# Performance work log

Hardware: AMD Instinct MI355X
Metric: run time of the kernel (lower is better)

## Reference

```python
"""Hybrid parallel-head-group diffusion backbone: 4 layers over latent tokens with an un-noised context prefix.

Inputs:  x (BATCH, SEQ, D_MODEL) noisy latent tokens on a flattened grid (row = t // GRID_W, col = t % GRID_W),
         c (BATCH, D_MODEL) per-sample conditioning vector, ctx (BATCH, CTX_LEN, D_MODEL) context tokens,
         c_ctx (D_MODEL,) learned constant modulation vector for context tokens, plus per-layer weights stacked on DEPTH.
Output:  latent stream (BATCH, SEQ, D_MODEL).
Each layer: adaLN-modulated pre-RMSNorm -> one combined input projection split into three head groups
(GQA with QK-norm + 2-D axial rotary | multi-head latent attention | multi-scale pooling mixer) ->
concatenation -> one output projection -> gated residual; then adaLN-modulated squared-ReLU MLP -> gated residual.
"""
import jax, jax.numpy as jnp
from jax import lax
import numpy as np

D_MODEL = 1024
BATCH = 8
SEQ = 8192
DEPTH = 4

GRID_W = 64
CTX_LEN = 256
Q_BLOCK = 128
ROPE_THETA = 10000.0
NORM_EPS = 1e-6

GQA_HEADS = 6
GQA_KV_HEADS = 2
GQA_GROUP = GQA_HEADS // GQA_KV_HEADS
HEAD_DIM = 64
MLA_HEADS = 6
MLA_NOPE = 64
MLA_ROPE = 32
MLA_QK = MLA_NOPE + MLA_ROPE
MLA_V = 64
MLA_Q_RANK = 256
MLA_KV_RANK = 128
POOL_WINDOWS = (2, 4, 8, 16)
POOL_GROUPS = len(POOL_WINDOWS)
POOL_GROUP_DIM = 64
POOL_WIDTH = POOL_GROUPS * POOL_GROUP_DIM

MIX_WIDTH = GQA_HEADS * HEAD_DIM + MLA_HEADS * MLA_V + POOL_WIDTH
IN_SIZES = (GQA_HEADS * HEAD_DIM, GQA_KV_HEADS * HEAD_DIM, GQA_KV_HEADS * HEAD_DIM,
            MLA_Q_RANK, MLA_KV_RANK, MLA_ROPE, POOL_WIDTH)
IN_WIDTH = sum(IN_SIZES)
D_FF = 4 * D_MODEL
N_MOD = 6


def rms_norm(x, g):
    xf = x.astype(jnp.float32)
    y = xf * lax.rsqrt(jnp.mean(xf * xf, axis=-1, keepdims=True) + NORM_EPS)
    return (y * g.astype(jnp.float32)).astype(x.dtype)


def modulate(h, shift, scale):
    return h * (1.0 + scale) + shift


def axial_rope_tables(length, rot_dim):
    rows = length // GRID_W
    row = jnp.repeat(jnp.arange(rows, dtype=jnp.float32), GRID_W)
    col = jnp.tile(jnp.arange(GRID_W, dtype=jnp.float32), rows)
    n = rot_dim // 4
    inv = ROPE_THETA ** (-jnp.arange(n, dtype=jnp.float32) / n)
    ang = jnp.concatenate([row[:, None] * inv, col[:, None] * inv], axis=-1)
    return jnp.cos(ang)[:, None, :], jnp.sin(ang)[:, None, :]


def apply_rope(x, cos, sin):
    half = x.shape[-1] // 2
    xf = x.astype(jnp.float32)
    x1, x2 = xf[..., :half], xf[..., half:]
    return jnp.concatenate([x1 * cos - x2 * sin, x1 * sin + x2 * cos], axis=-1).astype(x.dtype)


def attention(q, k, v, scale):
    b, hk, g, lq, dk = q.shape
    nb = lq // Q_BLOCK
    qb = jnp.moveaxis(q.reshape(b, hk, g, nb, Q_BLOCK, dk), 3, 0)

    def one_block(qi):
        s = jnp.einsum('bhgqd,bhkd->bhgqk', qi, k, preferred_element_type=jnp.float32) * scale
        p = jax.nn.softmax(s, axis=-1)
        return jnp.einsum('bhgqk,bhkd->bhgqd', p.astype(v.dtype), v)

    ob = lax.map(one_block, qb)
    return jnp.moveaxis(ob, 0, 3).reshape(b, hk, g, lq, v.shape[-1])


def merge_heads(o):
    b, hk, g, l, d = o.shape
    return o.transpose(0, 3, 1, 2, 4).reshape(b, l, hk * g * d)


def mixer_inputs(h, w_in, g_q_gqa, g_k_gqa, g_cq, g_ckv, w_uq, w_ukv, g_q_mla, g_k_mla, rope):
    """Combined input projection and per-group transforms. rope = None for context tokens."""
    b, l, _ = h.shape
    u = h @ w_in
    offs = np.cumsum(IN_SIZES)[:-1].tolist()
    u_q, u_k, u_v, u_cq, u_ckv, u_kr, pool_in = jnp.split(u, offs, axis=-1)
    qg = rms_norm(u_q.reshape(b, l, GQA_HEADS, HEAD_DIM), g_q_gqa)
    kg = rms_norm(u_k.reshape(b, l, GQA_KV_HEADS, HEAD_DIM), g_k_gqa)
    vg = u_v.reshape(b, l, GQA_KV_HEADS, HEAD_DIM)
    qm = (rms_norm(u_cq, g_cq) @ w_uq).reshape(b, l, MLA_HEADS, MLA_QK)
    kv = (rms_norm(u_ckv, g_ckv) @ w_ukv).reshape(b, l, MLA_HEADS, MLA_NOPE + MLA_V)
    k_rope = jnp.broadcast_to(u_kr[:, :, None, :], (b, l, MLA_HEADS, MLA_ROPE))
    km = jnp.concatenate([kv[..., :MLA_NOPE], k_rope], axis=-1)
    vm = kv[..., MLA_NOPE:]
    qm = rms_norm(qm, g_q_mla)
    km = rms_norm(km, g_k_mla)
    if rope is not None:
        cos_g, sin_g, cos_m, sin_m = rope
        qg = apply_rope(qg, cos_g, sin_g)
        kg = apply_rope(kg, cos_g, sin_g)
        qm = jnp.concatenate([qm[..., :MLA_NOPE], apply_rope(qm[..., MLA_NOPE:], cos_m, sin_m)], axis=-1)
        km = jnp.concatenate([km[..., :MLA_NOPE], apply_rope(km[..., MLA_NOPE:], cos_m, sin_m)], axis=-1)
    qg = qg.reshape(b, l, GQA_KV_HEADS, GQA_GROUP, HEAD_DIM).transpose(0, 2, 3, 1, 4)
    kg = kg.transpose(0, 2, 1, 3)
    vg = vg.transpose(0, 2, 1, 3)
    qm = qm.transpose(0, 2, 1, 3)[:, :, None]
    km = km.transpose(0, 2, 1, 3)
    vm = vm.transpose(0, 2, 1, 3)
    return qg, kg, vg, qm, km, vm, pool_in


def multiscale_pool(u, w_pool, ls_pool):
    b, l, _ = u.shape
    uf = u.astype(jnp.float32)
    cs = jnp.concatenate([jnp.zeros((b, 1, POOL_WIDTH), jnp.float32), jnp.cumsum(uf, axis=1)], axis=1)
    t = jnp.arange(l)
    outs = []
    for gi, w in enumerate(POOL_WINDOWS):
        lo = jnp.maximum(t - w // 2, 0)
        hi = jnp.minimum(t + w // 2, l)
        csg = cs[..., gi * POOL_GROUP_DIM:(gi + 1) * POOL_GROUP_DIM]
        s = jnp.take(csg, hi, axis=1) - jnp.take(csg, lo, axis=1)
        mean = s / (hi - lo).astype(jnp.float32)[None, :, None]
        outs.append(mean - uf[..., gi * POOL_GROUP_DIM:(gi + 1) * POOL_GROUP_DIM])
    y = jnp.stack(outs, axis=2).astype(u.dtype)
    y = jnp.einsum('blgc,gcd->blgd', y, w_pool).reshape(b, l, POOL_WIDTH)
    return y * ls_pool


def token_mix(qg, kg, vg, qm, km, vm, pool_in, w_pool, ls_pool, w_out):
    og = attention(qg, kg, vg, HEAD_DIM ** -0.5)
    om = attention(qm, km, vm, MLA_QK ** -0.5)
    op = multiscale_pool(pool_in, w_pool, ls_pool)
    return jnp.concatenate([merge_heads(og), merge_heads(om), op], axis=-1) @ w_out


def sq_relu_mlp(h, w1, w2):
    return jnp.square(jax.nn.relu(h @ w1)) @ w2


def setup_inputs(seed: int = 0) -> dict:
    key = jax.random.key(seed)
    ks = jax.random.split(key, 24)
    f32 = jnp.float32

    def dense(k, shape, fan_in, s=1.0):
        return jax.random.normal(k, shape, f32) * (s * fan_in ** -0.5)

    def gain(k, shape):
        return 1.0 + 0.1 * jax.random.normal(k, shape, f32)

    return {
        "x": jax.random.normal(ks[0], (BATCH, SEQ, D_MODEL), f32),
        "c": jax.random.normal(ks[1], (BATCH, D_MODEL), f32),
        "ctx": jax.random.normal(ks[2], (BATCH, CTX_LEN, D_MODEL), f32),
        "c_ctx": jax.random.normal(ks[3], (D_MODEL,), f32),
        "w_mod": dense(ks[4], (DEPTH, D_MODEL, N_MOD * D_MODEL), D_MODEL, 0.5),
        "b_mod": 0.02 * jax.random.normal(ks[5], (DEPTH, N_MOD * D_MODEL), f32),
        "g_norm1": gain(ks[6], (DEPTH, D_MODEL)),
        "g_norm2": gain(ks[7], (DEPTH, D_MODEL)),
        "w_in": dense(ks[8], (DEPTH, D_MODEL, IN_WIDTH), D_MODEL),
        "g_q_gqa": gain(ks[9], (DEPTH, HEAD_DIM)),
        "g_k_gqa": gain(ks[10], (DEPTH, HEAD_DIM)),
        "g_cq": gain(ks[11], (DEPTH, MLA_Q_RANK)),
        "g_ckv": gain(ks[12], (DEPTH, MLA_KV_RANK)),
        "w_uq": dense(ks[13], (DEPTH, MLA_Q_RANK, MLA_HEADS * MLA_QK), MLA_Q_RANK),
        "w_ukv": dense(ks[14], (DEPTH, MLA_KV_RANK, MLA_HEADS * (MLA_NOPE + MLA_V)), MLA_KV_RANK),
        "g_q_mla": gain(ks[15], (DEPTH, MLA_QK)),
        "g_k_mla": gain(ks[16], (DEPTH, MLA_QK)),
        "w_pool": dense(ks[17], (DEPTH, POOL_GROUPS, POOL_GROUP_DIM, POOL_GROUP_DIM), POOL_GROUP_DIM),
        "ls_pool": gain(ks[18], (DEPTH, POOL_WIDTH)),
        "w_out": dense(ks[19], (DEPTH, MIX_WIDTH, D_MODEL), MIX_WIDTH),
        "w_mlp1": dense(ks[20], (DEPTH, D_MODEL, D_FF), D_MODEL),
        "w_mlp2": dense(ks[21], (DEPTH, D_FF, D_MODEL), D_FF),
    }


def reference(x, c, ctx, c_ctx, w_mod, b_mod, g_norm1, g_norm2, w_in, g_q_gqa, g_k_gqa, g_cq, g_ckv,
              w_uq, w_ukv, g_q_mla, g_k_mla, w_pool, ls_pool, w_out, w_mlp1, w_mlp2):
    length = x.shape[1]
    cos_g, sin_g = axial_rope_tables(length, HEAD_DIM)
    cos_m, sin_m = axial_rope_tables(length, MLA_ROPE)
    rope = (cos_g.astype(x.dtype), sin_g.astype(x.dtype), cos_m.astype(x.dtype), sin_m.astype(x.dtype))
    x_lat, x_ctx = x, ctx
    for i in range(DEPTH):
        last = i == DEPTH - 1
        mod_lat = (jax.nn.silu(c) @ w_mod[i] + b_mod[i])[:, None, :]
        mod_ctx = (jax.nn.silu(c_ctx) @ w_mod[i] + b_mod[i])[None, None, :]
        sh1, sc1, gt1, sh2, sc2, gt2 = jnp.split(mod_lat, N_MOD, axis=-1)
        csh1, csc1, cgt1, csh2, csc2, cgt2 = jnp.split(mod_ctx, N_MOD, axis=-1)
        layer_w = (w_in[i], g_q_gqa[i], g_k_gqa[i], g_cq[i], g_ckv[i], w_uq[i], w_ukv[i], g_q_mla[i], g_k_mla[i])
        hc = modulate(rms_norm(x_ctx, g_norm1[i]), csh1, csc1)
        qg_c, kg_c, vg_c, qm_c, km_c, vm_c, pool_c = mixer_inputs(hc, *layer_w, None)
        h = modulate(rms_norm(x_lat, g_norm1[i]), sh1, sc1)
        qg, kg, vg, qm, km, vm, pool_l = mixer_inputs(h, *layer_w, rope)
        mix = token_mix(qg, jnp.concatenate([kg_c, kg], axis=2), jnp.concatenate([vg_c, vg], axis=2),
                        qm, jnp.concatenate([km_c, km], axis=2), jnp.concatenate([vm_c, vm], axis=2),
                        pool_l, w_pool[i], ls_pool[i], w_out[i])
        x_lat = x_lat + gt1 * mix
        x_lat = x_lat + gt2 * sq_relu_mlp(modulate(rms_norm(x_lat, g_norm2[i]), sh2, sc2), w_mlp1[i], w_mlp2[i])
        if not last:
            mix_c = token_mix(qg_c, kg_c, vg_c, qm_c, km_c, vm_c, pool_c, w_pool[i], ls_pool[i], w_out[i])
            x_ctx = x_ctx + cgt1 * mix_c
            x_ctx = x_ctx + cgt2 * sq_relu_mlp(modulate(rms_norm(x_ctx, g_norm2[i]), csh2, csc2),
                                               w_mlp1[i], w_mlp2[i])
    return x_lat
```

## Files before the change

### kernel.hip

```cpp
#include <hip/hip_runtime.h>
#include <hip/hip_cooperative_groups.h>
#include <cstdio>
#include <cstdint>
namespace cg = cooperative_groups;
namespace pg8 {
#define PG8_LAS __attribute__((address_space(3)))
typedef unsigned short bf16_t;
typedef short bf16x8 __attribute__((ext_vector_type(8)));
typedef float f32x4 __attribute__((ext_vector_type(4)));
typedef unsigned u32x4 __attribute__((ext_vector_type(4)));
constexpr int BM = 256, BK = 64, HALF = 128, HTB = HALF * BK * 2  , STAGE_BYTES = 8 * HTB, NXCD = 8, WGM = 8;

__host__ __device__ __forceinline__ int lds_byte(int r, int c) { const int st = (r >> 4) * 2 + (c >> 5), rr = r & 15, cc = c & 31, ob = rr * 64 + cc * 2; return st * 1024 + (ob ^ (((ob >> 9) & 1) << 5)); }
__host__ __device__ __forceinline__ void stage_rc(int b, int& R, int& C) { const int st = b / 1024, sb = b % 1024, swz = sb ^ (((sb >> 9) & 1) << 5); R = (st >> 1) * 16 + swz / 64; C = (st & 1) * 32 + (swz % 64) / 2; }
__host__ __device__ __forceinline__ int perm32(int rho) { const int n = rho >> 4, i = rho & 15; return 8 * (i >> 2) + 4 * n + (i & 3); }

struct Unit { int pm, pn, ks; };
struct Gemm { const bf16_t* A; const bf16_t* Bt; int M, N, K, ld; };

struct StaticOrder {
    int nM, nN, nwg, G, c, skipctx;
    __host__ __device__ void init(int M, int N, int G_, int c_, int skipctx_ = 0) { nM = M / BM; if (skipctx_) nM -= nM / 33; nN = N / BM; nwg = nM * nN; G = G_; c = c_; skipctx = skipctx_; }
    __host__ __device__ bool next(int i, Unit& u) const {
        const long L = (long)i * G + c; if (L >= nwg) return false;
// ... 243 lines not shown
constexpr size_t OFF_U = OFF_R;
constexpr size_t OFF_QMRAW = OFF_U, OFF_KVRAW = OFF_U + 768 * COLB;
constexpr size_t OFF_CQN = OFF_U + 1536 * COLB;
constexpr size_t OFF_CKVN = OFF_CQN + 256 * COLB;
constexpr size_t OFF_Y = OFF_CKVN + 128 * COLB;
constexpr size_t OFF_KR = OFF_Y + 256 * COLB;
constexpr size_t OFF_QG = OFF_KR + 32 * COLB;
constexpr size_t OFF_KG = OFF_QG + 384 * COLB;
constexpr size_t OFF_VTG = OFF_KG + 128 * COLB;
constexpr size_t OFF_QM = OFF_VTG + 128 * COLB;
constexpr size_t OFF_KM = OFF_QM + 576 * COLB;
constexpr size_t OFF_VTM = OFF_KM + 576 * COLB;
constexpr size_t OFF_MIX = OFF_VTM + 384 * COLB;
constexpr size_t OFF_REND = OFF_MIX + 1024 * COLB;
constexpr size_t OFF_A1 = OFF_R;
constexpr size_t WS_NEED = (OFF_REND > OFF_A1 + 4096 * COLB) ? OFF_REND : OFF_A1 + 4096 * COLB;
static_assert(OFF_MODP + 4 * DEPTH * 9 * NMOD * 4 <= OFF_ROPEG, "ws map");
static_assert(OFF_A1 + 4096 * COLB <= OFF_REND + 1, "A1 inside R");

struct Params {
    const float *x, *c, *ctx, *c_ctx, *w_mod, *b_mod, *g_norm1, *g_norm2, *w_in, *g_q_gqa, *g_k_gqa, *g_cq, *g_ckv, *w_uq, *w_ukv, *g_q_mla, *g_k_mla, *w_pool, *ls_pool, *w_out, *w_mlp1, *w_mlp2;
    float* out; unsigned char* ws;
};

__device__ __forceinline__ float bf2f(unsigned short h) { return __uint_as_float((unsigned)h << 16); }
__device__ __forceinline__ void unpack8(const u32x4 w, float (&v)[8]) {
    v[0] = __uint_as_float(w.x << 16); v[1] = __uint_as_float(w.x & 0xffff0000u); v[2] = __uint_as_float(w.y << 16); v[3] = __uint_as_float(w.y & 0xffff0000u);
    v[4] = __uint_as_float(w.z << 16); v[5] = __uint_as_float(w.z & 0xffff0000u); v[6] = __uint_as_float(w.w << 16); v[7] = __uint_as_float(w.w & 0xffff0000u);
}
__device__ __forceinline__ void unpack4(const u32x2 w, float (&v)[4]) {
    v[0] = __uint_as_float(w.x << 16); v[1] = __uint_as_float(w.x & 0xffff0000u); v[2] = __uint_as_float(w.y << 16); v[3] = __uint_as_float(w.y & 0xffff0000u);
}
__device__ __forceinline__ u32x4 pack8(const float (&v)[8]) { u32x4 w; w.x = pk2(v[0], v[1]); w.y = pk2(v[2], v[3]); w.z = pk2(v[4], v[5]); w.w = pk2(v[6], v[7]); return w; }
template <int M> __device__ __forceinline__ float swz_xor(float v) { return __int_as_float(__builtin_amdgcn_ds_swizzle(__float_as_int(v), (M << 10) | 0x1f)); }
__device__ __forceinline__ float xhalf_add(float v) { auto rr = __builtin_amdgcn_permlane32_swap(__float_as_uint(v), __float_as_uint(v), false, false); return __uint_as_float(rr[0]) + __uint_as_float(rr[1]); }
__device__ __forceinline__ float xhalf_max(float v) { auto rr = __builtin_amdgcn_permlane32_swap(__float_as_uint(v), __float_as_uint(v), false, false); return fmaxf(__uint_as_float(rr[0]), __uint_as_float(rr[1])); }
__device__ __forceinline__ float wave_sum(float v) {
    v += swz_xor<1>(v); v += swz_xor<2>(v); v += swz_xor<4>(v); v += swz_xor<8>(v); v += swz_xor<16>(v);
    return xhalf_add(v);
}
__device__ __forceinline__ int perm16(int p) { return (p & ~12) | ((p & 4) << 1) | ((p & 8) >> 1); }

__device__ __forceinline__ void transpose_item(const float* W, int K, int N, bf16_t* WT, LAS float* scr, int item, int lane) {
    const int nblk = N / 32, kb = item / nblk, nb = item % nblk, k0 = 64 * kb, n0 = 32 * nb;
#pragma unroll 8
    for (int i = 0; i < 32; ++i) { const int kk = 2 * i + (lane >> 5); scr[kk * 33 + (lane & 31)] = W[(size_t)(k0 + kk) * N + n0 + (lane & 31)]; }
    asm volatile("s_waitcnt lgkmcnt(0)" ::: "memory");
    const int c = lane & 7;
#pragma unroll
    for (int j = 0; j < 4; ++j) { const int n = (lane >> 3) + 8 * j; const LAS float* s = scr + (8 * c) * 33 + n;
        u32x4 o; o.x = pk2(s[0 * 33], s[1 * 33]); o.y = pk2(s[2 * 33], s[3 * 33]); o.z = pk2(s[4 * 33], s[5 * 33]); o.w = pk2(s[6 * 33], s[7 * 33]);
        *(u32x4*)(WT + (size_t)(n0 + n) * K + k0 + 8 * c) = o; }
    asm volatile("s_waitcnt lgkmcnt(0)" ::: "memory");
}

__device__ __forceinline__ void phase_prologue(const Params& p, LAS unsigned char* lds, int G) {
    const int tid = threadIdx.x, lane = tid & 63, wid = tid >> 6;
    const int gw = blockIdx.x * NWAVES + wid, ngw = G * NWAVES;
    const int gt = blockIdx.x * NTHREADS + tid, ngt = G * NTHREADS;
    unsigned char* ws = p.ws;
    LAS float* sv = (LAS float*)(lds + 71680);
    for (int i = tid; i < 9 * DM; i += NTHREADS) { const float v = (i < 8 * DM) ? p.c[i] : p.c_ctx[i - 8 * DM]; sv[i] = v / (1.f + __expf(-v)); }
    __syncthreads();
    {
        float* modp = (float*)(ws + OFF_MODP);
        for (int it = gt; it < DEPTH * 4 * NMOD; it += ngt) {
            const int n = it % NMOD, ks = (it / NMOD) & 3, l = it / (4 * NMOD);
            const float* w = p.w_mod + ((size_t)l * DM + ks * 256) * NMOD + n;
            float acc[9];
#pragma unroll
            for (int j = 0; j < 9; ++j) acc[j] = 0.f;
#pragma unroll 2
            for (int k = 0; k < 256; k += 4) {
                const float w0 = w[(size_t)k * NMOD], w1 = w[(size_t)(k + 1) * NMOD], w2 = w[(size_t)(k + 2) * NMOD], w3 = w[(size_t)(k + 3) * NMOD];
#pragma unroll
                for (int j = 0; j < 9; ++j) { const f32x4 s = *(const LAS f32x4*)(sv + j * DM + ks * 256 + k); acc[j] += s.x * w0 + s.y * w1 + s.z * w2 + s.w * w3; }
            }
#pragma unroll
            for (int j = 0; j < 9; ++j) modp[(((size_t)ks * DEPTH + l) * 9 + j) * NMOD + n] = acc[j];
        }
    }
    {
        LAS float* scr = (LAS float*)(lds + wid * 8704);
        constexpr int I_IN = 16 * 41, I_UQ = 4 * 18, I_UKV = 2 * 24, I_OUT = 12 * 32  , I_1 = 16 * 128, I_2 = 64 * 32, I_L = I_IN + I_UQ + I_UKV + I_OUT + I_1 + I_2;
        for (int it = gw; it < DEPTH * I_L; it += ngw) {
            const int l = it / I_L; int r = it - l * I_L;
            if (r < I_IN) { transpose_item(p.w_in + (size_t)l * DM * 1312, DM, 1312, (bf16_t*)(ws + OFF_WIN) + (size_t)l * UW * DM, scr, r, lane); continue; } r -= I_IN;
            if (r < I_UQ) { transpose_item(p.w_uq + (size_t)l * 256 * 576, 256, 576, (bf16_t*)(ws + OFF_WUQ) + (size_t)l * 768 * 256, scr, r, lane); continue; } r -= I_UQ;
            if (r < I_UKV) { transpose_item(p.w_ukv + (size_t)l * 128 * 768, 128, 768, (bf16_t*)(ws + OFF_WUKV) + (size_t)l * 768 * 128, scr, r, lane); continue; } r -= I_UKV;
            if (r < I_OUT) { transpose_item(p.w_out + (size_t)l * DM * DM, DM, DM, (bf16_t*)(ws + OFF_WOUT) + (size_t)l * DM * DM, scr, r, lane); continue; } r -= I_OUT;
            if (r < I_1) { transpose_item(p.w_mlp1 + (size_t)l * DM * DFF, DM, DFF, (bf16_t*)(ws + OFF_W1) + (size_t)l * DFF * DM, scr, r, lane); continue; } r -= I_1;
            transpose_item(p.w_mlp2 + (size_t)l * DFF * DM, DFF, DM, (bf16_t*)(ws + OFF_W2) + (size_t)l * DM * DFF, scr, r, lane);
        }
    }
    {
        const u32x4 z = {0u, 0u, 0u, 0u};
        constexpr int ZIN = 224 * DM / 8, ZUQ = 192 * 256 / 8;
        for (int it = gt; it < DEPTH * (ZIN + ZUQ); it += ngt) {
            const int l = it / (ZIN + ZUQ), r = it - l * (ZIN + ZUQ);
            if (r < ZIN) *(u32x4*)((bf16_t*)(ws + OFF_WIN) + (size_t)l * UW * DM + (size_t)1312 * DM + (size_t)r * 8) = z;
            else *(u32x4*)((bf16_t*)(ws + OFF_WUQ) + (size_t)l * 768 * 256 + (size_t)576 * 256 + (size_t)(r - ZIN) * 8) = z;
        }
    }
    {
        for (int it = gt; it < DEPTH * DM * 256; it += ngt) {
            const int kk = it & 255, n = (it >> 8) & (DM - 1), l = it >> 18;
            const int g = kk >> 6, cc = kk & 63;
            const float* wp = p.w_pool + (((size_t)l * 4 + g) * 64 + cc) * 64;
            const float* ls = p.ls_pool + l * 256 + g * 64;
            const float* wo = p.w_out + ((size_t)l * DM + 768 + g * 64) * DM + n;
            float acc = 0.f;
#pragma unroll 16
            for (int d = 0; d < 64; ++d) acc += (wp[d] * ls[d]) * wo[(size_t)d * DM];
            ((bf16_t*)(ws + OFF_WOUT))[((size_t)l * DM + n) * DM + 768 + kk] = (bf16_t)(pk2(acc, 0.f) & 0xffffu);
        }
    }
    {
        float* tg = (float*)(ws + OFF_ROPEG); float* tm = (float*)(ws + OFF_ROPEM);
        for (int it = gt; it < LSEQ * 48; it += ngt) {
            const int t = it / 48, j = it - t * 48;
            const int row = t >> 6, col = t & 63;
            double pos, e;
            if (j < 32) { pos = (j < 16) ? (double)row : (double)col; e = (double)(j & 15) / 16.0; }
            else { const int jj = j - 32; pos = (jj < 8) ? (double)row : (double)col; e = (double)(jj & 7) / 8.0; }
            const float inv = (float)exp2(-e * 13.287712379549449);
            const float angf = (float)pos * inv;
            const double a = (double)angf;
            const double kk = rint(a * 0.15915494309189535);
            const float rr = (float)(a - kk * 6.283185307179586);
            const float cs = __cosf(rr), sn = __sinf(rr);
            if (j < 32) { tg[t * 64 + j] = cs; tg[t * 64 + 32 + j] = sn; }
            else { tm[t * 32 + (j - 32)] = cs; tm[t * 32 + 16 + (j - 32)] = sn; }
        }
    }
}

__device__ __forceinline__ void phase_modfinal(const Params& p, int G) {
    const int gt = blockIdx.x * NTHREADS + threadIdx.x, ngt = G * NTHREADS;
    const float* modp = (const float*)(p.ws + OFF_MODP); float* mod = (float*)(p.ws + OFF_MOD);
    constexpr int TOT = DEPTH * 9 * NMOD;
    for (int it = gt; it < TOT; it += ngt) {
        const int n = it % NMOD, l = it / (9 * NMOD);
        mod[it] = p.b_mod[l * NMOD + n] + ((modp[it] + modp[TOT + it]) + (modp[2 * TOT + it] + modp[3 * TOT + it]));
    }
}

__device__ __forceinline__ f32x4 ldg4(const float* p) { return *(const f32x4*)p; }
__device__ __forceinline__ void phase_norm(const float* lat, const float* ctx, const float* g, const float* mod, int shoff, int scoff, bf16_t* H, int gw, int ngw, int lane) {
    constexpr int R = 3;
    f32x4 gg[4];
#pragma unroll
    for (int j = 0; j < 4; ++j) gg[j] = ldg4(g + 4 * (lane + 64 * j));
    for (int gi = gw; gi < NR / R; gi += ngw) {
        const int r0 = gi * R;
        f32x4 v[R][4]; const float* md[R];
#pragma unroll
        for (int q = 0; q < R; ++q) {
            const int r = r0 + q, b = r / LTOT, pp = r - b * LTOT;
            const float* xr;
            if (pp < LCTX) { xr = ctx + ((size_t)b * LCTX + pp) * DM; md[q] = mod + 8 * NMOD; }
            else { xr = lat + ((size_t)b * LSEQ + (pp - LCTX)) * DM; md[q] = mod + b * NMOD; }
#pragma unroll
            for (int j = 0; j < 4; ++j) v[q][j] = ((const f32x4*)xr)[lane + 64 * j];
        }
        f32x4 sh[R][4], sc[R][4];
#pragma unroll
        for (int q = 0; q < R; ++q)
#pragma unroll
            for (int j = 0; j < 4; ++j) { const int col = 4 * (lane + 64 * j); sh[q][j] = ldg4(md[q] + shoff + col); sc[q][j] = ldg4(md[q] + scoff + col); }
#pragma unroll
        for (int q = 0; q < R; ++q) {
            float ss = 0.f;
#pragma unroll
            for (int j = 0; j < 4; ++j) ss += (v[q][j].x * v[q][j].x + v[q][j].y * v[q][j].y) + (v[q][j].z * v[q][j].z + v[q][j].w * v[q][j].w);
            ss = wave_sum(ss);
            const float rstd = 1.0f / sqrtf(ss * (1.0f / DM) + EPS);
#pragma unroll
            for (int j = 0; j < 4; ++j) {
                const int col = 4 * (lane + 64 * j);
                const f32x4 y = (v[q][j] * rstd) * gg[j] * (sc[q][j] + 1.0f) + sh[q][j];
                u32x2 w; w.x = pk2(y.x, y.y); w.y = pk2(y.z, y.w);
                *(u32x2*)(H + (size_t)(r0 + q) * DM + col) = w;
            }
        }
    }
}

__device__ __forceinline__ void phase_prep1(const Params& p, int layer, int gw, int ngw, int lane) {
    constexpr int R = 2;
    unsigned char* ws = p.ws;
    const bf16_t* U = (const bf16_t*)(ws + OFF_U);
    bf16_t* Qg = (bf16_t*)(ws + OFF_QG); bf16_t* Kg = (bf16_t*)(ws + OFF_KG); bf16_t* Vg = (bf16_t*)(ws + OFF_VTG);
    bf16_t* CQn = (bf16_t*)(ws + OFF_CQN); bf16_t* CKVn = (bf16_t*)(ws + OFF_CKVN); bf16_t* KR = (bf16_t*)(ws + OFF_KR); bf16_t* Y = (bf16_t*)(ws + OFF_MIX) + 768;
    const float* tabg = (const float*)(ws + OFF_ROPEG);
    const int ch = (lane + 16) & 63;
    float g1[8], g2[8];
    {
        const float* gv = ((lane < 48) ? p.g_q_gqa : p.g_k_gqa) + layer * 64 + 8 * (lane & 7);
        const f32x4 a = ldg4(gv), b = ldg4(gv + 4);
        g1[0] = a.x; g1[1] = a.y; g1[2] = a.z; g1[3] = a.w; g1[4] = b.x; g1[5] = b.y; g1[6] = b.z; g1[7] = b.w;
        const float* gw2 = (ch < 16) ? (p.g_cq + layer * 256) : (ch < 48) ? (p.g_cq + layer * 256 + 8 * (ch - 16)) : (p.g_ckv + layer * 128 + 8 * (ch - 48));
        const f32x4 c = ldg4(gw2), d = ldg4(gw2 + 4);
        g2[0] = c.x; g2[1] = c.y; g2[2] = c.z; g2[3] = c.w; g2[4] = d.x; g2[5] = d.y; g2[6] = d.z; g2[7] = d.w;
    }
    const int gi_ = lane >> 4, half = 1 << gi_;
    for (int gidx = gw; gidx < NR / R; gidx += ngw) {
        const int r0 = gidx * R;
        u32x4 w1[R], w2[R], wk[R]; u32x2 wp[R], nb[R][16]; f32x4 rc[R][2], rs[R][2];
        bool isctx[R]; int lo[R], hi[R];
#pragma unroll
        for (int q = 0; q < R; ++q) {
            const int r = r0 + q, b = r / LTOT, pp = r - b * LTOT;
            isctx[q] = pp < LCTX; const int t = isctx[q] ? 0 : pp - LCTX;
            const bf16_t* u = U + (size_t)r * UW;
            w1[q] = *(const u32x4*)(u + 8 * lane);
            w2[q] = *(const u32x4*)(u + 512 + 8 * ch);
            wk[q] = *(const u32x4*)(u + 1024 + 8 * (lane & 3));
            wp[q] = *(const u32x2*)(u + 1056 + 4 * lane);
            const int tt = isctx[q] ? pp : t, len = isctx[q] ? LCTX : LSEQ;
            lo[q] = max(tt - half, 0); hi[q] = min(tt + half, len);
#pragma unroll
            for (int jj = 0; jj < 16; ++jj) {
                const int j = tt + jj - 8;
                nb[q][jj] = (u32x2){0u, 0u};
                if (j >= lo[q] && j < hi[q]) nb[q][jj] = *(const u32x2*)(u + (ptrdiff_t)(jj - 8) * UW + 1056 + 4 * lane);
            }
            const float* tb = tabg + (size_t)t * 64 + 8 * (lane & 3);
            rc[q][0] = ldg4(tb); rc[q][1] = ldg4(tb + 4); rs[q][0] = ldg4(tb + 32); rs[q][1] = ldg4(tb + 36);
        }
#pragma unroll
        for (int q = 0; q < R; ++q) {
            const int r = r0 + q;
            {
                float v[8]; unpack8(w1[q], v);
                float ss = 0.f;
#pragma unroll
                for (int i = 0; i < 8; ++i) ss += v[i] * v[i];
                ss += swz_xor<1>(ss); ss += swz_xor<2>(ss); ss += swz_xor<4>(ss);
                const float rstd = 1.0f / sqrtf(ss * (1.0f / 64.0f) + EPS);
#pragma unroll
                for (int i = 0; i < 8; ++i) v[i] = v[i] * rstd * g1[i];
                const float cs[8] = {rc[q][0].x, rc[q][0].y, rc[q][0].z, rc[q][0].w, rc[q][1].x, rc[q][1].y, rc[q][1].z, rc[q][1].w};
                const float sn[8] = {rs[q][0].x, rs[q][0].y, rs[q][0].z, rs[q][0].w, rs[q][1].x, rs[q][1].y, rs[q][1].z, rs[q][1].w};
                float o[8];
#pragma unroll
                for (int i = 0; i < 8; ++i) {
                    const float pr = swz_xor<4>(v[i]);
                    if (isctx[q]) o[i] = v[i];
                    else o[i] = ((lane & 7) < 4) ? (v[i] * cs[i] - pr * sn[i]) : (pr * sn[i] + v[i] * cs[i]);
                }
                if (lane < 48) {
#pragma unroll
                    for (int i = 0; i < 8; ++i) o[i] *= QSCALE_G;
                    *(u32x4*)(Qg + (size_t)r * 384 + 8 * lane) = pack8(o);
                } else *(u32x4*)(Kg + (size_t)r * 128 + 8 * (lane - 48)) = pack8(o);
            }
            {
                float v[8]; unpack8(w2[q], v);
                float ss = 0.f;
#pragma unroll
                for (int i = 0; i < 8; ++i) ss += v[i] * v[i];
                ss += swz_xor<1>(ss); ss += swz_xor<2>(ss); ss += swz_xor<4>(ss); ss += swz_xor<8>(ss);
                const float ss2 = ss + swz_xor<16>(ss);
                if (ch < 16) {
                    *(u32x4*)(Vg + (size_t)r * 128 + 8 * ch) = w2[q];
                } else if (ch < 48) {
                    const float rstd = 1.0f / sqrtf(ss2 * (1.0f / 256.0f) + EPS);
#pragma unroll
                    for (int i = 0; i < 8; ++i) v[i] = v[i] * rstd * g2[i];
                    *(u32x4*)(CQn + (size_t)r * 256 + 8 * (ch - 16)) = pack8(v);
                } else {
                    const float rstd = 1.0f / sqrtf(ss * (1.0f / 128.0f) + EPS);
#pragma unroll
                    for (int i = 0; i < 8; ++i) v[i] = v[i] * rstd * g2[i];
                    *(u32x4*)(CKVn + (size_t)r * 128 + 8 * (ch - 48)) = pack8(v);
                }
            }
            if (lane < 4) *(u32x4*)(KR + (size_t)r * 32 + 8 * lane) = wk[q];
            {
                float v[4]; unpack4(wp[q], v);
                float s[4] = {0.f, 0.f, 0.f, 0.f};
#pragma unroll
                for (int jj = 0; jj < 16; ++jj) { float nv[4]; unpack4(nb[q][jj], nv);
#pragma unroll
                    for (int i = 0; i < 4; ++i) s[i] += nv[i]; }
                const float inv = 1.0f / (float)(hi[q] - lo[q]);
                u32x2 w; w.x = pk2(s[0] * inv - v[0], s[1] * inv - v[1]); w.y = pk2(s[2] * inv - v[2], s[3] * inv - v[3]);
                *(u32x2*)(Y + (size_t)r * 1024 + 4 * lane) = w;
            }
        }
    }
}

__device__ __forceinline__ void phase_prep2(const Params& p, int layer, int gw, int ngw, int lane) {
    constexpr int R = 3;
    unsigned char* ws = p.ws;
    const bf16_t* QMraw = (const bf16_t*)(ws + OFF_QMRAW); const bf16_t* KVraw = (const bf16_t*)(ws + OFF_KVRAW); const bf16_t* KR = (const bf16_t*)(ws + OFF_KR);
    bf16_t* Qm = (bf16_t*)(ws + OFF_QM); bf16_t* Km = (bf16_t*)(ws + OFF_KM);
    const float* tabm = (const float*)(ws + OFF_ROPEM);
    const int h = (lane < 48) ? (lane >> 3) : 5, j8 = lane & 7; const bool act = lane < 48;
    float gn[2][8], gr[2][4];
#pragma unroll
    for (int which = 0; which < 2; ++which) {
        const float* gv = (which == 0 ? p.g_q_mla : p.g_k_mla) + layer * 96;
        const f32x4 a = ldg4(gv + 8 * j8), b = ldg4(gv + 8 * j8 + 4), c = ldg4(gv + 64 + 4 * j8);
        gn[which][0] = a.x; gn[which][1] = a.y; gn[which][2] = a.z; gn[which][3] = a.w; gn[which][4] = b.x; gn[which][5] = b.y; gn[which][6] = b.z; gn[which][7] = b.w;
        gr[which][0] = c.x; gr[which][1] = c.y; gr[which][2] = c.z; gr[which][3] = c.w;
    }
    for (int gidx = gw; gidx < NR / R; gidx += ngw) {
        const int r0 = gidx * R;
        u32x4 wn[R][2]; u32x2 wr[R][2]; f32x4 rc[R], rs[R]; bool isctx[R];
#pragma unroll
        for (int q = 0; q < R; ++q) {
            const int r = r0 + q, b = r / LTOT, pp = r - b * LTOT;
            isctx[q] = pp < LCTX; const int t = isctx[q] ? 0 : pp - LCTX;
            wn[q][0] = *(const u32x4*)(QMraw + (size_t)r * 768 + h * 96 + 8 * j8); wr[q][0] = *(const u32x2*)(QMraw + (size_t)r * 768 + h * 96 + 64 + 4 * j8);
            wn[q][1] = *(const u32x4*)(KVraw + (size_t)r * 768 + h * 128 + 8 * j8); wr[q][1] = *(const u32x2*)(KR + (size_t)r * 32 + 4 * j8);
            const float* tb = tabm + (size_t)t * 32 + 4 * (j8 & 3);
            rc[q] = ldg4(tb); rs[q] = ldg4(tb + 16);
        }
#pragma unroll
        for (int q = 0; q < R; ++q) {
            const int r = r0 + q;
            const float cs[4] = {rc[q].x, rc[q].y, rc[q].z, rc[q].w}, sn[4] = {rs[q].x, rs[q].y, rs[q].z, rs[q].w};
#pragma unroll
            for (int which = 0; which < 2; ++which) {
                float vn[8], vr[4]; unpack8(wn[q][which], vn); unpack4(wr[q][which], vr);
                float ss = 0.f;
#pragma unroll
                for (int i = 0; i < 8; ++i) ss += vn[i] * vn[i];
#pragma unroll
                for (int i = 0; i < 4; ++i) ss += vr[i] * vr[i];
                ss += swz_xor<1>(ss); ss += swz_xor<2>(ss); ss += swz_xor<4>(ss);
                const float rstd = 1.0f / sqrtf(ss * (1.0f / 96.0f) + EPS);
                const float qs = which == 0 ? QSCALE_M : 1.0f;
#pragma unroll
                for (int i = 0; i < 8; ++i) vn[i] = vn[i] * rstd * gn[which][i] * qs;
#pragma unroll
                for (int i = 0; i < 4; ++i) vr[i] = vr[i] * rstd * gr[which][i];
                float o[4];
#pragma unroll
                for (int i = 0; i < 4; ++i) {
                    const float pr = swz_xor<4>(vr[i]);
                    if (isctx[q]) o[i] = vr[i];
                    else o[i] = (j8 < 4) ? (vr[i] * cs[i] - pr * sn[i]) : (pr * sn[i] + vr[i] * cs[i]);
                    o[i] *= qs;
                }
                if (act) {
                    bf16_t* dst = (which == 0 ? Qm : Km) + (size_t)r * 576 + h * 96;
                    *(u32x4*)(dst + 8 * j8) = pack8(vn);
                    u32x2 w; w.x = pk2(o[0], o[1]); w.y = pk2(o[2], o[3]);
                    *(u32x2*)(dst + 64 + 4 * j8) = w;
                }
            }
        }
    }
}

typedef short s16x4 __attribute__((ext_vector_type(4)));
__device__ __forceinline__ s16x4 vtr(LAS unsigned char* p) { return __builtin_bit_cast(s16x4, __builtin_amdgcn_ds_read_tr16_b64_v4i16((LAS s16x4*)p)); }
constexpr float ATT_BMAX = 56.0f;
template <int DK> struct AttnCtx {
    static constexpr int KSTR = DK * 2 + 16, VSTR = 192, NDS = DK / 16, KCH = DK / 8, KBUF = 64 * 208, VBUF = 64 * 192;
};
template <int DK, int PAR, bool HASNEXT, bool LDK, bool LDV, bool STK>
__device__ __forceinline__ void attn_step(LAS unsigned char* lds, f32x16& C0, f32x16& C1, f32x16& N0, f32x16& N1, f32x16& o0, f32x16& o1, float& l,
                                          const bf16x8 (&qf)[DK / 16], const bf16_t* kg0, const bf16_t* kg1, const bf16_t* vg, size_t kstep, size_t vstep, int t,
                                          bool has1, int kl0, int kl1, int vl, int aoffk, int aoffv,
                                          u32x4& ldk0, u32x4& ldk1, u32x4& ldv, const u32x4& stk0, const u32x4& stk1, const u32x4& stv) {
    using A = AttnCtx<DK>;
    LAS unsigned char* Kb = lds + ((PAR ^ 1) * A::KBUF);
    LAS unsigned char* Vb = lds + 2 * A::KBUF + PAR * A::VBUF;
    __builtin_amdgcn_s_setprio(1);
    if (LDK) { ldk0 = *(const u32x4*)(kg0 + (size_t)(t + 3) * kstep); if (has1) ldk1 = *(const u32x4*)(kg1 + (size_t)(t + 3) * kstep); }
    if (LDV) ldv = *(const u32x4*)(vg + (size_t)(t + 2) * vstep);
    bf16x8 kf[A::NDS][2];
    if (HASNEXT) {
#pragma unroll
        for (int ds = 0; ds < A::NDS; ++ds) {
            kf[ds][0] = *(const LAS bf16x8*)(Kb + aoffk + ds * 32);
            kf[ds][1] = *(const LAS bf16x8*)(Kb + aoffk + 32 * A::KSTR + ds * 32);
        }
    }
    s16x4 vlo[4][2], vhi[4][2];
#pragma unroll
    for (int j = 0; j < 2; ++j) {
        vlo[j][0] = vtr(Vb + aoffv + j * 16 * A::VSTR); vhi[j][0] = vtr(Vb + aoffv + (j * 16 + 8) * A::VSTR);
        vlo[j][1] = vtr(Vb + aoffv + j * 16 * A::VSTR + 64); vhi[j][1] = vtr(Vb + aoffv + (j * 16 + 8) * A::VSTR + 64);
    }
    if (HASNEXT) {
        f32x16 z;
#pragma unroll
        for (int i = 0; i < 16; ++i) z[i] = 0.f;
#pragma unroll
        for (int ds = 0; ds < A::NDS; ++ds) {
            N0 = __builtin_amdgcn_mfma_f32_32x32x16_bf16(kf[ds][0], qf[ds], ds == 0 ? z : N0, 0, 0, 0);
            N1 = __builtin_amdgcn_mfma_f32_32x32x16_bf16(kf[ds][1], qf[ds], ds == 0 ? z : N1, 0, 0, 0);
        }
    }
#pragma unroll
// ... 288 lines not shown
        __builtin_amdgcn_s_waitcnt(0);
        unsigned nloc = b.st[0], nx = b.st[1];
        if (nloc == 0u) { xcd_barrier_complete(bar, b.x, nloc, nx); b.st[0] = nloc; b.st[1] = nx; }
        const unsigned old = xb_add(&bar[XB_XSUB(b.x)], 1u);
        const unsigned gen = old / nloc;
        if (old + 1u == (gen + 1u) * nloc) {
            __builtin_amdgcn_fence(__ATOMIC_RELEASE, "agent");
            asm volatile("s_waitcnt vmcnt(0)" ::: "memory");
            const unsigned og = xb_add(&bar[XB_TOP], 1u);
            const unsigned tg = og / nx;
            if (og + 1u == (tg + 1u) * nx) xb_add(&bar[XB_TOPGEN], 1u);
            else XB_SPIN(xb_ld(&bar[XB_TOPGEN]) == tg, bar);
            __builtin_amdgcn_fence(__ATOMIC_ACQUIRE, "agent");
            xb_add(&bar[XB_XGEN(b.x)], 1u);
            asm volatile("s_waitcnt vmcnt(0)" ::: "memory");
        } else {
            XB_SPIN(xb_ld(&bar[XB_XGEN(b.x)]) == gen, bar);
            __builtin_amdgcn_fence(__ATOMIC_ACQUIRE, "agent");
            asm volatile("s_waitcnt vmcnt(0)" ::: "memory");
        }
    }
    __syncthreads();
}

__global__ void __launch_bounds__(NTHREADS, 2) mega_fwd(Params p) {
    extern __shared__ __attribute__((aligned(16))) unsigned char lds_raw[];
    LAS unsigned char* lds = (LAS unsigned char*)lds_raw;
    cg::grid_group grid = cg::this_grid();
    const int G = gridDim.x;
    const int ngw = G * NWAVES;
#define FRESH_IDS() int tid = threadIdx.x; asm volatile("" : "+v"(tid)); const int lane = tid & 63, gw = blockIdx.x * NWAVES + (tid >> 6)
    unsigned char* ws = p.ws;
    float* xctx = (float*)(ws + OFF_XCTX);
    const float* modall = (const float*)(ws + OFF_MOD);
    bf16_t* H = (bf16_t*)(ws + OFF_H);

#ifndef NO_PRO
    if (threadIdx.x < 2) ((LAS unsigned*)(lds + 131072))[threadIdx.x] = 0u;
    __syncthreads();
    (void)xcd_barrier_post((unsigned*)(ws + OFF_BAR), (volatile LAS unsigned*)(lds + 131072));
#define GSYNC() do { XcdBarrier b_; b_.bar = (unsigned*)(p.ws + OFF_BAR); b_.x = xb_xcc_id(); b_.st = (volatile LAS unsigned*)(lds + 131072); xcd_barrier(b_); } while (0)
    phase_prologue(p, lds, G);
#endif
    if (p.ws == nullptr) grid.sync();
    GSYNC();
    phase_modfinal(p, G);
    GSYNC();

    for (int layer = 0; layer < DEPTH; ++layer) {
        const float* mod = modall + (size_t)layer * 9 * NMOD;
        const float* src_lat = layer == 0 ? p.x : p.out;
        const float* src_ctx = layer == 0 ? p.ctx : xctx;
        { FRESH_IDS(); phase_norm(src_lat, src_ctx, p.g_norm1 + layer * DM, mod, 0, DM, H, gw, ngw, lane); }
        GSYNC();
#ifndef NO_G1
        {
            pg8::Gemm g{H, (const bf16_t*)(ws + OFF_WIN) + (size_t)layer * UW * DM, NR, UW, DM};
            pg8::StaticOrder S; S.init(NR, UW, G, (int)blockIdx.x);
            pg8::EpiBf16<0> E{(bf16_t*)(ws + OFF_U), UW, 0, nullptr, 1312};
            pg8::gemm_phase<pg8::EpiBf16<0>, pg8::StaticOrder, true, true>(lds, g, S, E);
        }
#endif
        GSYNC();
#ifndef NO_PREP
        { FRESH_IDS(); phase_prep1(p, layer, gw, ngw, lane); }
#endif
        GSYNC();
#ifndef NO_G2
        {
            pg8::Gemm g{(const bf16_t*)(ws + OFF_CQN), (const bf16_t*)(ws + OFF_WUQ) + (size_t)layer * 768 * 256, NR, 768, 256};
            pg8::StaticOrder S; S.init(NR, 768, G, (int)blockIdx.x);
            pg8::EpiBf16<0> E{(bf16_t*)(ws + OFF_QMRAW), 768, 0, nullptr, 576};
            pg8::gemm_phase<pg8::EpiBf16<0>, pg8::StaticOrder, true, true>(lds, g, S, E);
        }
#endif
#ifndef NO_G3
        {
            pg8::Gemm g{(const bf16_t*)(ws + OFF_CKVN), (const bf16_t*)(ws + OFF_WUKV) + (size_t)layer * 768 * 128, NR, 768, 128};
            pg8::StaticOrder S; S.init(NR, 768, G, (int)blockIdx.x);
            pg8::EpiBf16<0> E{(bf16_t*)(ws + OFF_KVRAW), 768, 0, nullptr, 768};
            pg8::gemm_phase<pg8::EpiBf16<0>, pg8::StaticOrder, true, true>(lds, g, S, E);
        }
#endif
        GSYNC();
#ifndef NO_PREP
        { FRESH_IDS(); phase_prep2(p, layer, gw, ngw, lane); }
#endif
        GSYNC();
#ifndef NO_ATTN
        phase_attn(p, lds, G, layer != DEPTH - 1, layer);
#endif
        GSYNC();
#ifndef NO_G5
        {
            pg8::Gemm g{(const bf16_t*)(ws + OFF_MIX), (const bf16_t*)(ws + OFF_WOUT) + (size_t)layer * DM * DM, NR, DM, DM};
            pg8::StaticOrder S; S.init(NR, DM, G, (int)blockIdx.x, layer == DEPTH - 1);
            pg8::EpiResid E{src_lat, src_ctx, p.out, xctx, mod + 2 * DM};
            pg8::gemm_phase<pg8::EpiResid, pg8::StaticOrder, true, true>(lds, g, S, E);
        }
#endif
        GSYNC();
        { FRESH_IDS(); phase_norm(p.out, xctx, p.g_norm2 + layer * DM, mod, 3 * DM, 4 * DM, H, gw, ngw, lane); }
        GSYNC();
#ifndef NO_G6
        {
            pg8::Gemm g{H, (const bf16_t*)(ws + OFF_W1) + (size_t)layer * DFF * DM, NR, DFF, DM};
            pg8::StaticOrder S; S.init(NR, DFF, G, (int)blockIdx.x, layer == DEPTH - 1);
            pg8::EpiBf16<2> E{(bf16_t*)(ws + OFF_A1), DFF, 0, nullptr, DFF};
            pg8::gemm_phase<pg8::EpiBf16<2>, pg8::StaticOrder, true, true>(lds, g, S, E);
        }
#endif
        GSYNC();
#ifndef NO_G7
        {
            pg8::Gemm g{(const bf16_t*)(ws + OFF_A1), (const bf16_t*)(ws + OFF_W2) + (size_t)layer * DM * DFF, NR, DM, DFF};
            pg8::StaticOrder S; S.init(NR, DM, G, (int)blockIdx.x, layer == DEPTH - 1);
            pg8::EpiResid E{p.out, xctx, p.out, xctx, mod + 5 * DM};
            pg8::gemm_phase<pg8::EpiResid, pg8::StaticOrder, true, true>(lds, g, S, E);
        }
#endif
        GSYNC();
    }
}

extern "C" void kernel_launch(void* const* d_in, const int* in_sizes, int n_in, void* d_out, int out_size, void* d_ws, size_t ws_size, hipStream_t stream) {
    static int grid_blocks = 0;
    if (grid_blocks == 0) {
        if (n_in != 22 || ws_size < WS_NEED) { fprintf(stderr, "kernel_launch: need 22 inputs and %zu bytes of workspace; got %d inputs, %zu bytes\n", (size_t)WS_NEED, n_in, ws_size); grid_blocks = -1; return; }
        int dev = 0, cus = 0, per_cu = 0;
        hipGetDevice(&dev);
        hipDeviceGetAttribute(&cus, hipDeviceAttributeMultiprocessorCount, dev);
        hipFuncSetAttribute((const void*)mega_fwd, hipFuncAttributeMaxDynamicSharedMemorySize, LDS_BYTES);
        hipOccupancyMaxActiveBlocksPerMultiprocessor(&per_cu, (const void*)mega_fwd, NTHREADS, LDS_BYTES);
        if (per_cu < 1) per_cu = 1;
        (void)hipGetLastError();
        grid_blocks = cus * per_cu;
        if (grid_blocks > 256) grid_blocks = 256;
    }
    if (grid_blocks < 0) return;
    Params p{};
    p.x = (const float*)d_in[0]; p.c = (const float*)d_in[1]; p.ctx = (const float*)d_in[2]; p.c_ctx = (const float*)d_in[3];
    p.w_mod = (const float*)d_in[4]; p.b_mod = (const float*)d_in[5]; p.g_norm1 = (const float*)d_in[6]; p.g_norm2 = (const float*)d_in[7];
    p.w_in = (const float*)d_in[8]; p.g_q_gqa = (const float*)d_in[9]; p.g_k_gqa = (const float*)d_in[10]; p.g_cq = (const float*)d_in[11]; p.g_ckv = (const float*)d_in[12];
    p.w_uq = (const float*)d_in[13]; p.w_ukv = (const float*)d_in[14]; p.g_q_mla = (const float*)d_in[15]; p.g_k_mla = (const float*)d_in[16];
    p.w_pool = (const float*)d_in[17]; p.ls_pool = (const float*)d_in[18]; p.w_out = (const float*)d_in[19]; p.w_mlp1 = (const float*)d_in[20]; p.w_mlp2 = (const float*)d_in[21];
    p.out = (float*)d_out; p.ws = (unsigned char*)d_ws;
    (void)hipMemsetAsync((unsigned char*)d_ws + OFF_BAR, 0, XCD_BAR_WORDS * 4, stream);
    void* args[] = {&p};
    hipError_t e = hipLaunchCooperativeKernel((const void*)mega_fwd, dim3(grid_blocks), dim3(NTHREADS), args, LDS_BYTES, stream);
    if (e != hipSuccess) fprintf(stderr, "cooperative launch failed: %s (grid %d)\n", hipGetErrorString(e), grid_blocks);
}
```

Measured before the change: 16.01 ms.

## Unfold pool projection from output weight into separate block-diagonal GEMM

Stops folding the pooling projection and layer scale into the output-projection weights. It builds a block-diagonal 256x256 pool weight and runs an extra GEMM that turns the pooled Y buffer into the pool columns of the mix buffer. The output projection now transposes the full w_out instead. The precompute loop that multiplied w_pool by w_out per element goes away, but each layer gains a GEMM over all rows. Several activation loads are also switched to nontemporal loads to reduce cache pollution.

```diff
diff --git a/kernel.hip b/kernel.hip
--- a/kernel.hip
+++ b/kernel.hip
@@ -349,7 +349,7 @@
     }
     {
         LAS float* scr = (LAS float*)(lds + wid * 8704);
-        constexpr int I_IN = 16 * 41, I_UQ = 4 * 18, I_UKV = 2 * 24, I_OUT = 12 * 32  , I_1 = 16 * 128, I_2 = 64 * 32, I_L = I_IN + I_UQ + I_UKV + I_OUT + I_1 + I_2;
+        constexpr int I_IN = 16 * 41, I_UQ = 4 * 18, I_UKV = 2 * 24, I_OUT = 16 * 32, I_1 = 16 * 128, I_2 = 64 * 32, I_L = I_IN + I_UQ + I_UKV + I_OUT + I_1 + I_2;
         for (int it = gw; it < DEPTH * I_L; it += ngw) {
             const int l = it / I_L; int r = it - l * I_L;
             if (r < I_IN) { transpose_item(p.w_in + (size_t)l * DM * 1312, DM, 1312, (bf16_t*)(ws + OFF_WIN) + (size_t)l * UW * DM, scr, r, lane); continue; } r -= I_IN;
@@ -370,16 +370,12 @@
         }
     }
     {
-        for (int it = gt; it < DEPTH * DM * 256; it += ngt) {
-            const int kk = it & 255, n = (it >> 8) & (DM - 1), l = it >> 18;
-            const int g = kk >> 6, cc = kk & 63;
-            const float* wp = p.w_pool + (((size_t)l * 4 + g) * 64 + cc) * 64;
-            const float* ls = p.ls_pool + l * 256 + g * 64;
-            const float* wo = p.w_out + ((size_t)l * DM + 768 + g * 64) * DM + n;
-            float acc = 0.f;
-#pragma unroll 16
-            for (int d = 0; d < 64; ++d) acc += (wp[d] * ls[d]) * wo[(size_t)d * DM];
-            ((bf16_t*)(ws + OFF_WOUT))[((size_t)l * DM + n) * DM + 768 + kk] = (bf16_t)(pk2(acc, 0.f) & 0xffffu);
+        bf16_t* wp = (bf16_t*)(ws + OFF_WPOOL);
+        for (int it = gt; it < DEPTH * 65536; it += ngt) {
+            const int l = it >> 16, n = (it >> 8) & 255, k = it & 255;
+            const int g = n >> 6, d = n & 63, g2 = k >> 6, cc = k & 63;
+            const float v = (g == g2) ? p.w_pool[(((size_t)l * 4 + g) * 64 + cc) * 64 + d] * p.ls_pool[l * 256 + n] : 0.f;
+            wp[it] = (bf16_t)(pk2(v, 0.f) & 0xffffu);
         }
     }
     {
@@ -428,7 +424,7 @@
             if (pp < LCTX) { xr = ctx + ((size_t)b * LCTX + pp) * DM; md[q] = mod + 8 * NMOD; }
             else { xr = lat + ((size_t)b * LSEQ + (pp - LCTX)) * DM; md[q] = mod + b * NMOD; }
 #pragma unroll
-            for (int j = 0; j < 4; ++j) v[q][j] = ((const f32x4*)xr)[lane + 64 * j];
+            for (int j = 0; j < 4; ++j) v[q][j] = __builtin_nontemporal_load((const f32x4*)xr + lane + 64 * j);
         }
         f32x4 sh[R][4], sc[R][4];
 #pragma unroll
@@ -458,7 +454,7 @@
     unsigned char* ws = p.ws;
     const bf16_t* U = (const bf16_t*)(ws + OFF_U);
     bf16_t* Qg = (bf16_t*)(ws + OFF_QG); bf16_t* Kg = (bf16_t*)(ws + OFF_KG); bf16_t* Vg = (bf16_t*)(ws + OFF_VTG);
-    bf16_t* CQn = (bf16_t*)(ws + OFF_CQN); bf16_t* CKVn = (bf16_t*)(ws + OFF_CKVN); bf16_t* KR = (bf16_t*)(ws + OFF_KR); bf16_t* Y = (bf16_t*)(ws + OFF_MIX) + 768;
+    bf16_t* CQn = (bf16_t*)(ws + OFF_CQN); bf16_t* CKVn = (bf16_t*)(ws + OFF_CKVN); bf16_t* KR = (bf16_t*)(ws + OFF_KR); bf16_t* Y = (bf16_t*)(ws + OFF_Y);
     const float* tabg = (const float*)(ws + OFF_ROPEG);
     const int ch = (lane + 16) & 63;
     float g1[8], g2[8];
@@ -480,8 +476,8 @@
             const int r = r0 + q, b = r / LTOT, pp = r - b * LTOT;
             isctx[q] = pp < LCTX; const int t = isctx[q] ? 0 : pp - LCTX;
             const bf16_t* u = U + (size_t)r * UW;
-            w1[q] = *(const u32x4*)(u + 8 * lane);
-            w2[q] = *(const u32x4*)(u + 512 + 8 * ch);
+            w1[q] = __builtin_nontemporal_load((const u32x4*)(u + 8 * lane));
+            w2[q] = __builtin_nontemporal_load((const u32x4*)(u + 512 + 8 * ch));
             wk[q] = *(const u32x4*)(u + 1024 + 8 * (lane & 3));
             wp[q] = *(const u32x2*)(u + 1056 + 4 * lane);
             const int tt = isctx[q] ? pp : t, len = isctx[q] ? LCTX : LSEQ;
@@ -553,7 +549,7 @@
                     for (int i = 0; i < 4; ++i) s[i] += nv[i]; }
                 const float inv = 1.0f / (float)(hi[q] - lo[q]);
                 u32x2 w; w.x = pk2(s[0] * inv - v[0], s[1] * inv - v[1]); w.y = pk2(s[2] * inv - v[2], s[3] * inv - v[3]);
-                *(u32x2*)(Y + (size_t)r * 1024 + 4 * lane) = w;
+                *(u32x2*)(Y + (size_t)r * 256 + 4 * lane) = w;
             }
         }
     }
@@ -581,8 +577,8 @@
         for (int q = 0; q < R; ++q) {
             const int r = r0 + q, b = r / LTOT, pp = r - b * LTOT;
             isctx[q] = pp < LCTX; const int t = isctx[q] ? 0 : pp - LCTX;
-            wn[q][0] = *(const u32x4*)(QMraw + (size_t)r * 768 + h * 96 + 8 * j8); wr[q][0] = *(const u32x2*)(QMraw + (size_t)r * 768 + h * 96 + 64 + 4 * j8);
-            wn[q][1] = *(const u32x4*)(KVraw + (size_t)r * 768 + h * 128 + 8 * j8); wr[q][1] = *(const u32x2*)(KR + (size_t)r * 32 + 4 * j8);
+            wn[q][0] = __builtin_nontemporal_load((const u32x4*)(QMraw + (size_t)r * 768 + h * 96 + 8 * j8)); wr[q][0] = __builtin_nontemporal_load((const u32x2*)(QMraw + (size_t)r * 768 + h * 96 + 64 + 4 * j8));
+            wn[q][1] = __builtin_nontemporal_load((const u32x4*)(KVraw + (size_t)r * 768 + h * 128 + 8 * j8)); wr[q][1] = *(const u32x2*)(KR + (size_t)r * 32 + 4 * j8);
             const float* tb = tabm + (size_t)t * 32 + 4 * (j8 & 3);
             rc[q] = ldg4(tb); rs[q] = ldg4(tb + 16);
         }
@@ -1037,6 +1033,14 @@
             pg8::gemm_phase<pg8::EpiBf16<0>, pg8::StaticOrder, true, true>(lds, g, S, E);
         }
 #endif
+#ifndef NO_G4
+        {
+            pg8::Gemm g{(const bf16_t*)(ws + OFF_Y), (const bf16_t*)(ws + OFF_WPOOL) + (size_t)layer * 65536, NR, 256, 256};
+            pg8::StaticOrder S; S.init(NR, 256, G, (int)blockIdx.x);
+            pg8::EpiBf16<0> E{(bf16_t*)(ws + OFF_MIX), 1024, 768, nullptr, 256};
+            pg8::gemm_phase<pg8::EpiBf16<0>, pg8::StaticOrder, true, true>(lds, g, S, E);
+        }
+#endif
         GSYNC();
 #ifndef NO_PREP
         { FRESH_IDS(); phase_prep2(p, layer, gw, ngw, lane); }
```

After: 15.94 ms. About the same (-0.4%).
